# Performance work log

Measured on AMD Instinct MI355X. Metric: run time of the kernel, lower is better.

## Reference

```python
"""Two layers of a hybrid decoder trunk: parallel NSA-style sparse attention and Hawk/Griffin RG-LRU mixers,
merged by per-channel sigmoid gates, followed by a squared-ReLU MLP.

Inputs:  x (BATCH, SEQ, D_MODEL) float32 plus per-layer parameters stacked on a leading DEPTH axis.
Output:  (BATCH, SEQ, D_MODEL) float32.
"""
import jax, jax.numpy as jnp
from jax import lax
import numpy as np

D_MODEL = 1024
BATCH = 4
SEQ = 4096
DEPTH = 2

N_HEADS_A = 8
HEAD_DIM = 64
N_KV_GROUPS = 2
Q_PER_GROUP = N_HEADS_A // N_KV_GROUPS
D_ATTN = N_HEADS_A * HEAD_DIM
D_KV = N_KV_GROUPS * HEAD_DIM
CMP_BLOCK = 32
CMP_STRIDE = 16
CMP_HIDDEN = 256
SLC_BLOCK = 64
N_SELECT = 16
N_LOCAL = 2
WINDOW = 512
Q_CHUNK = 128
ATTN_SCALE = HEAD_DIM ** -0.5
NEG = -1e30
FORCE_SCORE = 1e4
D_RNN = D_MODEL
N_RNN_BLOCKS = 16
RNN_BLOCK = D_RNN // N_RNN_BLOCKS
CONV_WIDTH = 4
LRU_C = 8.0
D_FF = 4 * D_MODEL
EPS = 1e-6

IN_SIZES = (D_ATTN, D_KV, D_KV, D_KV, D_KV, D_KV, D_KV, N_HEADS_A * 3, D_RNN, D_RNN, D_MODEL, D_MODEL)
IN_SPLITS = tuple(int(v) for v in np.cumsum(IN_SIZES)[:-1])
D_IN = int(sum(IN_SIZES))


def rms_norm(x, w):
    xf = x.astype(jnp.float32)
    var = jnp.mean(xf * xf, axis=-1, keepdims=True)
    return (xf * lax.rsqrt(var + EPS) * w.astype(jnp.float32)).astype(x.dtype)


def masked_softmax(s, mask):
    s = jnp.where(mask, s.astype(jnp.float32), NEG)
    m = jnp.max(s, axis=-1, keepdims=True)
    e = jnp.where(mask, jnp.exp(s - m), 0.0)
    return e / jnp.maximum(jnp.sum(e, axis=-1, keepdims=True), 1e-20)


def compress_blocks(k, pos, w1, w2):
    """k: (B,S,G,dh) -> compressed keys (B,G,NC,dh); blocks of CMP_BLOCK with stride CMP_STRIDE."""
    B, S = k.shape[0], k.shape[1]
    kb = k.reshape(B, S // CMP_STRIDE, CMP_STRIDE, N_KV_GROUPS, HEAD_DIM)
    blocks = jnp.concatenate([kb[:, :-1], kb[:, 1:]], axis=2) + pos[:, None, :]
    nc = blocks.shape[1]
    flat = blocks.transpose(0, 1, 3, 2, 4).reshape(B, nc, N_KV_GROUPS, CMP_BLOCK * HEAD_DIM)
    c = jax.nn.gelu(flat @ w1) @ w2
    return c.transpose(0, 2, 1, 3)


def nsa_attention(q, k_cmp, v_cmp, k_slc, v_slc, k_win, v_win, gates, pos_k, pos_v, ck_w1, ck_w2, cv_w1, cv_w2):
    """q: (B,S,H,dh); k_*/v_*: (B,S,G,dh); gates: (B,S,H,3) in (0,1). Returns (B,S,D_ATTN)."""
    B, S = q.shape[0], q.shape[1]
    G, R, dh = N_KV_GROUPS, Q_PER_GROUP, HEAD_DIM
    nb = S // SLC_BLOCK
    nc = S // CMP_STRIDE - 1
    nqb = S // Q_CHUNK
    k_sel = min(N_SELECT, nb)
    r_s = SLC_BLOCK // CMP_STRIDE
    r_c = CMP_BLOCK // CMP_STRIDE
    off = r_s + r_c - 2

    qh = q.reshape(B, S, G, R, dh).transpose(0, 2, 3, 1, 4)
    gh = gates.reshape(B, S, G, R, 3).transpose(0, 2, 3, 1, 4)
    kc = compress_blocks(k_cmp, pos_k, ck_w1, ck_w2)
    vc = compress_blocks(v_cmp, pos_v, cv_w1, cv_w2)
    ks_blk = k_slc.transpose(0, 2, 1, 3).reshape(B, G, nb, SLC_BLOCK, dh)
    vs_blk = v_slc.transpose(0, 2, 1, 3).reshape(B, G, nb, SLC_BLOCK, dh)
    pad_w = ((0, 0), (0, 0), (WINDOW, 0), (0, 0))
    kw_pad = jnp.pad(k_win.transpose(0, 2, 1, 3), pad_w)
    vw_pad = jnp.pad(v_win.transpose(0, 2, 1, 3), pad_w)
    cmp_end = jnp.arange(nc) * CMP_STRIDE + CMP_BLOCK - 1
    blk = jnp.arange(nb)
    gather = jax.vmap(jax.vmap(lambda blocks, ix: blocks[ix]))

    def chunk(qb):
        t0 = qb * Q_CHUNK
        qc = lax.dynamic_slice_in_dim(qh, t0, Q_CHUNK, axis=3)
        gc = lax.dynamic_slice_in_dim(gh, t0, Q_CHUNK, axis=3)
        tpos = t0 + jnp.arange(Q_CHUNK)
        s = jnp.einsum('bgrcd,bgnd->bgrcn', qc, kc) * ATTN_SCALE
        p_cmp = masked_softmax(s, cmp_end[None, :] <= tpos[:, None])
        o_cmp = jnp.einsum('bgrcn,bgnd->bgrcd', p_cmp, vc.astype(jnp.float32))
        ps = jnp.pad(p_cmp.sum(axis=2), ((0, 0), (0, 0), (0, 0), (off, 0)))
        imp = 0.0
        for m in range(r_s):
            for n in range(r_c):
                st = off - m - n
                imp = imp + ps[..., st:st + r_s * (nb - 1) + 1:r_s]
        cur = tpos // SLC_BLOCK
        valid_b = blk[None, :] <= cur[:, None]
        forced = (blk[None, :] == 0) | (blk[None, :] > cur[:, None] - N_LOCAL)
        score = jnp.where(valid_b, jnp.where(forced, FORCE_SCORE, imp), NEG)
        top_s, idx = lax.top_k(score, k_sel)
        sel_ok = top_s > NEG / 2
        ksel = gather(ks_blk, idx).reshape(B, G, Q_CHUNK, k_sel * SLC_BLOCK, dh)
        vsel = gather(vs_blk, idx).reshape(B, G, Q_CHUNK, k_sel * SLC_BLOCK, dh)
        kpos = idx[..., None] * SLC_BLOCK + jnp.arange(SLC_BLOCK)
        m_slc = (sel_ok[..., None] & (kpos <= tpos[:, None, None])).reshape(B, G, 1, Q_CHUNK, k_sel * SLC_BLOCK)
        s = jnp.einsum('bgrcd,bgcnd->bgrcn', qc, ksel) * ATTN_SCALE
        o_slc = jnp.einsum('bgrcn,bgcnd->bgrcd', masked_softmax(s, m_slc), vsel.astype(jnp.float32))
        kw = lax.dynamic_slice_in_dim(kw_pad, t0, Q_CHUNK + WINDOW, axis=2)
        vw = lax.dynamic_slice_in_dim(vw_pad, t0, Q_CHUNK + WINDOW, axis=2)
        kpos_w = t0 - WINDOW + jnp.arange(Q_CHUNK + WINDOW)
        diff = tpos[:, None] - kpos_w[None, :]
        m_win = (diff >= 0) & (diff < WINDOW) & (kpos_w[None, :] >= 0)
        s = jnp.einsum('bgrcd,bgnd->bgrcn', qc, kw) * ATTN_SCALE
        o_win = jnp.einsum('bgrcn,bgnd->bgrcd', masked_softmax(s, m_win), vw.astype(jnp.float32))
        out = gc[..., 0:1] * o_cmp + gc[..., 1:2] * o_slc + gc[..., 2:3] * o_win
        return out.astype(q.dtype)

    res = lax.map(chunk, jnp.arange(nqb))
    return res.transpose(1, 0, 4, 2, 3, 5).reshape(B, S, D_ATTN)


def rg_lru_branch(xr, gate, conv_w, conv_b, w_a, b_a, w_i, b_i, lam):
    """Griffin recurrent block: causal conv(4) -> RG-LRU, times GeLU gate branch. (B,S,D_RNN)."""
    B, S = xr.shape[0], xr.shape[1]
    xp = jnp.pad(xr, ((0, 0), (CONV_WIDTH - 1, 0), (0, 0)))
    xc = conv_b
    for i in range(CONV_WIDTH):
        xc = xc + xp[:, i:i + S] * conv_w[i]
    xb = xc.reshape(B, S, N_RNN_BLOCKS, RNN_BLOCK)
    r = jax.nn.sigmoid(jnp.einsum('bshi,hij->bshj', xb, w_a).reshape(B, S, D_RNN) + b_a)
    ig = jax.nn.sigmoid(jnp.einsum('bshi,hij->bshj', xb, w_i).reshape(B, S, D_RNN) + b_i)
    log_a = -LRU_C * r.astype(jnp.float32) * jax.nn.softplus(-lam.astype(jnp.float32))
    a = jnp.exp(log_a)
    bt = jnp.sqrt(-jnp.expm1(2.0 * log_a)) * (ig * xc).astype(jnp.float32)

    def combine(lhs, rhs):
        a1, b1 = lhs
        a2, b2 = rhs
        return a1 * a2, a2 * b1 + b2

    _, h = lax.associative_scan(combine, (a, bt), axis=1)
    return h.astype(xr.dtype) * jax.nn.gelu(gate)


def setup_inputs(seed: int = 0) -> dict:
    key = jax.random.key(seed)
    ks = jax.random.split(key, 24)
    f32 = jnp.float32

    def nrm(k, shape, fan_in):
        return jax.random.normal(k, shape, f32) * (fan_in ** -0.5)

    a_c = jax.random.uniform(ks[17], (DEPTH, D_RNN), f32, 0.9, 0.999)
    s_l = a_c ** (1.0 / LRU_C)
    lam = jnp.log(s_l) - jnp.log1p(-s_l)
    return {
        "x": jax.random.normal(ks[0], (BATCH, SEQ, D_MODEL), f32),
        "norm1_w": 1.0 + 0.02 * jax.random.normal(ks[1], (DEPTH, D_MODEL), f32),
        "w_in": nrm(ks[2], (DEPTH, D_MODEL, D_IN), D_MODEL),
        "cmp_pos_k": 0.1 * jax.random.normal(ks[3], (DEPTH, CMP_BLOCK, HEAD_DIM), f32),
        "cmp_pos_v": 0.1 * jax.random.normal(ks[4], (DEPTH, CMP_BLOCK, HEAD_DIM), f32),
        "cmp_k_w1": nrm(ks[5], (DEPTH, CMP_BLOCK * HEAD_DIM, CMP_HIDDEN), CMP_BLOCK * HEAD_DIM),
        "cmp_k_w2": nrm(ks[6], (DEPTH, CMP_HIDDEN, HEAD_DIM), CMP_HIDDEN),
        "cmp_v_w1": nrm(ks[7], (DEPTH, CMP_BLOCK * HEAD_DIM, CMP_HIDDEN), CMP_BLOCK * HEAD_DIM),
        "cmp_v_w2": nrm(ks[8], (DEPTH, CMP_HIDDEN, HEAD_DIM), CMP_HIDDEN),
        "conv_w": nrm(ks[9], (DEPTH, CONV_WIDTH, D_RNN), CONV_WIDTH),
        "conv_b": 0.01 * jax.random.normal(ks[10], (DEPTH, D_RNN), f32),
        "lru_w_a": nrm(ks[11], (DEPTH, N_RNN_BLOCKS, RNN_BLOCK, RNN_BLOCK), RNN_BLOCK),
        "lru_b_a": 0.01 * jax.random.normal(ks[12], (DEPTH, D_RNN), f32),
        "lru_w_i": nrm(ks[13], (DEPTH, N_RNN_BLOCKS, RNN_BLOCK, RNN_BLOCK), RNN_BLOCK),
        "lru_b_i": 0.01 * jax.random.normal(ks[14], (DEPTH, D_RNN), f32),
        "lru_lambda": lam,
        "w_up_attn": nrm(ks[15], (DEPTH, D_ATTN, D_MODEL), D_ATTN),
        "w_up_rnn": nrm(ks[16], (DEPTH, D_RNN, D_MODEL), D_RNN),
        "w_out": nrm(ks[18], (DEPTH, D_MODEL, D_MODEL), D_MODEL),
        "norm2_w": 1.0 + 0.02 * jax.random.normal(ks[19], (DEPTH, D_MODEL), f32),
        "mlp_w1": nrm(ks[20], (DEPTH, D_MODEL, D_FF), D_MODEL),
        "mlp_w2": nrm(ks[21], (DEPTH, D_FF, D_MODEL), D_FF),
        "final_norm_w": 1.0 + 0.02 * jax.random.normal(ks[22], (D_MODEL,), f32),
    }


def reference(x, norm1_w, w_in, cmp_pos_k, cmp_pos_v, cmp_k_w1, cmp_k_w2, cmp_v_w1, cmp_v_w2,
              conv_w, conv_b, lru_w_a, lru_b_a, lru_w_i, lru_b_i, lru_lambda,
              w_up_attn, w_up_rnn, w_out, norm2_w, mlp_w1, mlp_w2, final_norm_w):
    B, S = x.shape[0], x.shape[1]
    for l in range(DEPTH):
        xn = rms_norm(x, norm1_w[l])
        z = xn @ w_in[l]
        (q, k_c, v_c, k_s, v_s, k_w, v_w, g_nsa, xr, gr, g_a, g_b) = jnp.split(z, IN_SPLITS, axis=-1)
        kv_shape = (B, S, N_KV_GROUPS, HEAD_DIM)
        attn = nsa_attention(
            q.reshape(B, S, N_HEADS_A, HEAD_DIM),
            k_c.reshape(kv_shape), v_c.reshape(kv_shape),
            k_s.reshape(kv_shape), v_s.reshape(kv_shape),
            k_w.reshape(kv_shape), v_w.reshape(kv_shape),
            jax.nn.sigmoid(g_nsa).reshape(B, S, N_HEADS_A, 3),
            cmp_pos_k[l], cmp_pos_v[l], cmp_k_w1[l], cmp_k_w2[l], cmp_v_w1[l], cmp_v_w2[l])
        rnn = rg_lru_branch(xr, gr, conv_w[l], conv_b[l], lru_w_a[l], lru_b_a[l],
                            lru_w_i[l], lru_b_i[l], lru_lambda[l])
        merged = jax.nn.sigmoid(g_a) * (attn @ w_up_attn[l]) + jax.nn.sigmoid(g_b) * (rnn @ w_up_rnn[l])
        x = x + merged @ w_out[l]
        hn = rms_norm(x, norm2_w[l])
        x = x + jnp.square(jax.nn.relu(hn @ mlp_w1[l])) @ mlp_w2[l]
    return rms_norm(x, final_norm_w)
```

## Files before the change

kernel.hip:

```cpp
#include <hip/hip_runtime.h>
#include <hip/hip_cooperative_groups.h>
#include <cstdio>
#include <cstdint>
namespace cg = cooperative_groups;
namespace pg8 {
#define PG8_LAS __attribute__((address_space(3)))
typedef unsigned short bf16_t;
typedef short bf16x8 __attribute__((ext_vector_type(8)));
typedef float f32x4 __attribute__((ext_vector_type(4)));
typedef unsigned u32x4 __attribute__((ext_vector_type(4)));
constexpr int BM = 256, BK = 64, HALF = 128, HTB = HALF * BK * 2  , STAGE_BYTES = 8 * HTB, NXCD = 8, WGM = 8;

__host__ __device__ __forceinline__ int lds_byte(int r, int c) { const int st = (r >> 4) * 2 + (c >> 5), rr = r & 15, cc = c & 31, ob = rr * 64 + cc * 2; return st * 1024 + (ob ^ (((ob >> 9) & 1) << 5)); }
__host__ __device__ __forceinline__ void stage_rc(int b, int& R, int& C) { const int st = b / 1024, sb = b % 1024, swz = sb ^ (((sb >> 9) & 1) << 5); R = (st >> 1) * 16 + swz / 64; C = (st & 1) * 32 + (swz % 64) / 2; }
__host__ __device__ __forceinline__ int perm32(int rho) { const int n = rho >> 4, i = rho & 15; return 8 * (i >> 2) + 4 * n + (i & 3); }

struct Unit { int pm, pn; };
struct Gemm { const bf16_t* A; const bf16_t* Bt; int M, N, K, lda; };

struct StaticOrder {
    int nM, nN, nwg, G, c;
    __host__ __device__ void init(int M, int N, int G_, int c_) { nM = M / BM; nN = N / BM; nwg = nM * nN; G = G_; c = c_; }
    __host__ __device__ bool next(int i, Unit& u) const {
        const long L = (long)i * G + c; if (L >= nwg) return false;
// ... 107 lines not shown
                for (int m = 0; m < 4; ++m)
#pragma unroll
                    for (int n = 0; n < 2; ++n) acc[a][b][m][n] = (f32x4){0.f, 0.f, 0.f, 0.f};
        cur = nxt; cA = nA; cB = nB; ++ui;
        if constexpr (ALIGN_EPI) { if (wr == 1) PG8_BAR; }
    }
    PG8_WAIT_V(0);
    if constexpr (!ALIGN_EPI) { if (wr == 0) PG8_BAR; }
    PG8_BAR;
    if constexpr (Epi::AFTER_DRAIN) { E.fused(acc, cur, wr, wc, fr, fq, lds, wid, lane); S.done(cur); }
#undef PG8_SA
#undef PG8_SB
#undef PG8_STAGE
#undef PG8_LDA
#undef PG8_LDB
#undef PG8_MMA
#undef PG8_WAIT_V
#undef PG8_WAIT_L
#undef PG8_BAR
#undef PG8_SCHED
}
}
using pg8::bf16_t; using pg8::bf16x8; using pg8::f32x4; using pg8::u32x4;
typedef float f32x16 __attribute__((ext_vector_type(16)));
typedef unsigned u32x2 __attribute__((ext_vector_type(2)));
typedef short s16x4 __attribute__((ext_vector_type(4)));

constexpr int BATCH = 4, SEQ = 4096, DM = 1024, TOK = BATCH * SEQ, DEPTH = 2, DFF = 4096;
constexpr int LDZ = 5376, NIN = 5632, DIN = 5400;
constexpr int ZQ = 0, ZKC = 512, ZVC = 640, ZKS = 768, ZVS = 896, ZKW = 1024, ZVW = 1152, ZXR = 1280, ZGR = 2304, ZGA = 3328, ZGB = 4352;
constexpr float EPSN = 1e-6f;
constexpr float QSCALE = 0.125f * 1.4426950408889634f;
constexpr int NTHREADS = 512;
constexpr int LDS_BYTES = 147456;

constexpr size_t MiB = 1u << 20;
constexpr size_t W_IN = 0, W_UPA = 11 * MiB, W_UPR = 12 * MiB, W_OUT = 14 * MiB, W_1 = 16 * MiB, W_2 = 24 * MiB, W_CK1 = 32 * MiB, W_CV1 = 33 * MiB,
                 W_CK2 = 34 * MiB, W_CV2 = 34 * MiB + 32768, W_A = 34 * MiB + 65536, W_I = 34 * MiB + 65536 + 131072;
constexpr size_t WS_W = 0, WS_Z = 36 * MiB, WS_XB = 204 * MiB, WS_GN = 236 * MiB, WS_SSQ = 238 * MiB, WS_KC = 243 * MiB, WS_VCT = 243 * MiB + 262144,
                 WS_VT = 244 * MiB, WS_AGG = 252 * MiB, WS_END = 254 * MiB;

struct Args { const float* in[23]; float* out; unsigned char* ws; };
typedef const __attribute__((address_space(4))) Args* ArgsP;
__device__ __forceinline__ int tid_now(int wave_s) { int t; asm volatile("v_mbcnt_lo_u32_b32 %0, -1, 0\n\tv_mbcnt_hi_u32_b32 %0, -1, %0\n\tv_lshl_add_u32 %0, %1, 6, %0" : "=&v"(t) : "s"(wave_s)); return t; }
__device__ __forceinline__ Args load_args() {
    Args r{};
#if defined(__HIP_DEVICE_COMPILE__)
    ArgsP p = (ArgsP)__builtin_amdgcn_kernarg_segment_ptr(); asm volatile("" : "+s"(p));
#pragma unroll
    for (int i = 0; i < 23; ++i) r.in[i] = p->in[i];
    r.out = p->out; r.ws = p->ws;
#endif
    return r;
}

__device__ __forceinline__ unsigned f2bf(float f) { unsigned u = __builtin_bit_cast(unsigned, f); return (u + 0x7fffu + ((u >> 16) & 1u)) >> 16; }
__device__ __forceinline__ unsigned pk2(float lo, float hi) { return pg8::cvt_pk_bf16(lo, hi); }
__device__ __forceinline__ float bf2f(unsigned short v) { return __builtin_bit_cast(float, (unsigned)v << 16); }
__device__ __forceinline__ float bflo(unsigned v) { return __builtin_bit_cast(float, v << 16); }
__device__ __forceinline__ float bfhi(unsigned v) { return __builtin_bit_cast(float, v & 0xffff0000u); }
__device__ __forceinline__ float sigmoidf_(float x) { return 1.0f / (1.0f + __expf(-x)); }
__device__ __forceinline__ float gelu_tanh(float x) {
    const float y = 0.7978845608028654f * (x + 0.044715f * x * x * x);
    const float e = __expf(2.0f * y);
    const float th = 1.0f - 2.0f / (e + 1.0f);
    return 0.5f * x * (1.0f + th);
// ... 317 lines not shown
        d[0] = bflo(v.x); d[1] = bfhi(v.x); d[2] = bflo(v.y); d[3] = bfhi(v.y); d[4] = bflo(v.z); d[5] = bfhi(v.z); d[6] = bflo(v.w); d[7] = bfhi(v.w);
    }
    __syncthreads();
    {
        const int ch = tid & 63, tg = tid >> 6, cg_ = h * 64 + ch;
        const float* cw = a.in[9] + (size_t)l * 4 * DM + cg_;
        const float w0 = cw[0], w1 = cw[DM], w2 = cw[2 * DM], w3 = cw[3 * DM], cb = a.in[10][l * DM + cg_];
#pragma unroll
        for (int k = 0; k < 8; ++k) {
            const int tok = tg * 8 + k;
            float xc = cb;
            xc += XRf[(tok + 0) * 64 + ch] * w0; xc += XRf[(tok + 1) * 64 + ch] * w1; xc += XRf[(tok + 2) * 64 + ch] * w2; xc += XRf[(tok + 3) * 64 + ch] * w3;
            XC[tok * 65 + ch] = xc; XCB[tok * 72 + ch] = (bf16_t)f2bf(xc);
        }
    }
    __syncthreads();
    {
        const bf16_t* WA = (const bf16_t*)(a.ws + WS_W + W_A) + h * 4096;
        const bf16_t* WI = (const bf16_t*)(a.ws + WS_W + W_I) + h * 4096;
#pragma unroll
        for (int q = 0; q < 2; ++q) {
            const int pr = 2 * wid + q, mt = pr >> 2, nt = pr & 3;
            f32x4 ca = {0.f, 0.f, 0.f, 0.f}, ci = {0.f, 0.f, 0.f, 0.f};
#pragma unroll
            for (int ks = 0; ks < 2; ++ks) {
                const bf16x8 af = *(const bf16x8*)(XCB + (16 * mt + fr) * 72 + 32 * ks + 8 * fq);
                const bf16x8 ba = *(const bf16x8*)(WA + (16 * nt + fr) * 64 + 32 * ks + 8 * fq);
                const bf16x8 bi = *(const bf16x8*)(WI + (16 * nt + fr) * 64 + 32 * ks + 8 * fq);
                ca = __builtin_amdgcn_mfma_f32_16x16x32_bf16(af, ba, ca, 0, 0, 0);
                ci = __builtin_amdgcn_mfma_f32_16x16x32_bf16(af, bi, ci, 0, 0, 0);
            }
            const int j = 16 * nt + fr, cg_ = h * 64 + j;
            const float ba_ = a.in[12][l * DM + cg_], bi_ = a.in[14][l * DM + cg_], lam = a.in[15][l * DM + cg_];
            const float sp = log1pf(expf(-lam));
#pragma unroll
            for (int e = 0; e < 4; ++e) {
                const int tok = 16 * mt + 4 * fq + e;
                const float r = sigmoidf_(ca[e] + ba_), ig = sigmoidf_(ci[e] + bi_);
                const float log_a = -8.0f * r * sp;
                const float av = expf(log_a);
                const float bt = sqrtf(-expm1f(2.0f * log_a)) * (ig * XC[tok * 65 + j]);
                AA[tok * 65 + j] = av; BB[tok * 65 + j] = bt;
            }
        }
    }
    __syncthreads();
    const int ch = tid & 63, sg = tid >> 6;
    float av[8], bv[8];
    {
        float A = 1.f, H = 0.f;
#pragma unroll
        for (int k = 0; k < 8; ++k) { av[k] = AA[(sg * 8 + k) * 65 + ch]; bv[k] = BB[(sg * 8 + k) * 65 + ch]; H = av[k] * H + bv[k]; A *= av[k]; }
        SEGA[sg * 64 + ch] = A; SEGH[sg * 64 + ch] = H;
    }
    float* AGG = (float*)(a.ws + WS_AGG);
    if (PASS == 2 && tid < 64) {
        float Hc = 0.f;
        for (int cc = 0; cc < c; ++cc) { const float2 ah = *(const float2*)(AGG + ((size_t)(b * 64 + cc) * DM + h * 64 + tid) * 2); Hc = ah.x * Hc + ah.y; }
        CAR[tid] = Hc;
    }
    __syncthreads();
    if (PASS == 1) {
        if (tid < 64) {
            float Ac = 1.f, Hc = 0.f;
#pragma unroll
            for (int s = 0; s < 8; ++s) { const float sa = SEGA[s * 64 + tid]; Hc = sa * Hc + SEGH[s * 64 + tid]; Ac *= sa; }
            float2 o; o.x = Ac; o.y = Hc;
            *(float2*)(AGG + ((size_t)(b * 64 + c) * DM + h * 64 + tid) * 2) = o;
        }
    } else {
        float H = CAR[ch];
        for (int s = 0; s < sg; ++s) H = SEGA[s * 64 + ch] * H + SEGH[s * 64 + ch];
        bf16_t* gp = Z + (size_t)(b * SEQ + c * 64 + sg * 8) * LDZ + ZGR + h * 64 + ch;
#pragma unroll
        for (int k = 0; k < 8; ++k) {
            H = av[k] * H + bv[k];
            const float gate = bf2f(gp[(size_t)k * LDZ]);
            gp[(size_t)k * LDZ] = (bf16_t)f2bf(H * gelu_tanh(gate));
        }
    }
    __syncthreads();
}

constexpr int AL_K = 0, AL_V = 18432, AL_PS = 36864, AL_IMP = 103424, AL_SEL = 119808;
constexpr int PSLD = 260;
constexpr float NEGF = -1e30f;

template <int MODE>
__device__ __forceinline__ void attn_tile(const unsigned char* Kt, const unsigned char* Vt, const bf16x8 (&qr)[4], int lo, int hi, float& m, float& l, float inv,
                                          f32x16& o0, f32x16& o1, float* psrow, int lane) {
    const int r = lane & 31, hh = lane >> 5;
    f32x16 p[2];
#pragma unroll
    for (int kt = 0; kt < 2; ++kt) {
        f32x16 acc = {};
#pragma unroll
        for (int s = 0; s < 4; ++s) {
            const bf16x8 kf = *(const bf16x8*)(Kt + (32 * kt + r) * 144 + (16 * s + 8 * hh) * 2);
            acc = __builtin_amdgcn_mfma_f32_32x32x16_bf16(kf, qr[s], acc, 0, 0, 0);
        }
        p[kt] = acc;
        __builtin_amdgcn_sched_barrier(0);
    }
    const bool full = __all((lo <= 0) && (hi >= 63));
    if (!full) {
        const int lo2 = lo - 4 * hh, hi2 = hi - 4 * hh;
#pragma unroll
        for (int kt = 0; kt < 2; ++kt)
#pragma unroll
            for (int rg = 0; rg < 16; ++rg) { const int kc = 32 * kt + (rg & 3) + 8 * (rg >> 2); if (kc < lo2 || kc > hi2) p[kt][rg] = NEGF; }
    }
    float mn = m;
    if (MODE != 1) {
        float tm = NEGF;
#pragma unroll
        for (int kt = 0; kt < 2; ++kt)
#pragma unroll
            for (int rg = 0; rg < 16; ++rg) tm = fmaxf(tm, p[kt][rg]);
        tm = fmaxf(tm, __shfl_xor(tm, 32));
        mn = fmaxf(m, tm);
        const float alpha = __builtin_amdgcn_exp2f(m - mn);
        l *= alpha;
        if (MODE == 2) { o0 = o0 * alpha; o1 = o1 * alpha; }
        m = mn;
    }
    float sum = 0.f;
#pragma unroll
    for (int kt = 0; kt < 2; ++kt)
#pragma unroll
        for (int rg = 0; rg < 16; ++rg) {
            const float s = p[kt][rg];
            float e = (s > -1e29f) ? __builtin_amdgcn_exp2f(s - mn) : 0.f;
            if (MODE == 1) e *= inv;
            p[kt][rg] = e; sum += e;
        }
    if (MODE != 1) l += sum;
    if (MODE == 0) return;
    if (MODE == 1) {
        float* psrow2 = psrow + 4 * hh;
#pragma unroll
        for (int kt = 0; kt < 2; ++kt)
#pragma unroll
            for (int rg = 0; rg < 16; ++rg) {
                float v = p[kt][rg]; v += __shfl_xor(v, 1); v += __shfl_xor(v, 2);
                if ((lane & 3) == 0) psrow2[32 * kt + (rg & 3) + 8 * (rg >> 2)] = v;
            }
    }
#pragma unroll
    for (int s = 0; s < 4; ++s) {
        const int kt = s >> 1, rb = 8 * (s & 1);
        u32x4 pw;
        pw.x = pk2(p[kt][rb + 0], p[kt][rb + 1]); pw.y = pk2(p[kt][rb + 2], p[kt][rb + 3]); pw.z = pk2(p[kt][rb + 4], p[kt][rb + 5]); pw.w = pk2(p[kt][rb + 6], p[kt][rb + 7]);
        const bf16x8 pf = __builtin_bit_cast(bf16x8, pw);
#pragma unroll
        for (int dt = 0; dt < 2; ++dt) {
            const unsigned char* vp = Vt + (32 * dt + r) * 144 + (16 * s + 4 * hh) * 2;
            const u32x2 v0 = *(const u32x2*)vp, v1 = *(const u32x2*)(vp + 16);
            u32x4 vw; vw.x = v0.x; vw.y = v0.y; vw.z = v1.x; vw.w = v1.y;
            const bf16x8 vf = __builtin_bit_cast(bf16x8, vw);
            if (dt == 0) o0 = __builtin_amdgcn_mfma_f32_32x32x16_bf16(vf, pf, o0, 0, 0, 0);
            else o1 = __builtin_amdgcn_mfma_f32_32x32x16_bf16(vf, pf, o1, 0, 0, 0);
        }
        __builtin_amdgcn_sched_barrier(0);
    }
}

__device__ __forceinline__ void attn_unit(const Args& a, int b, int g, int qt, unsigned char* lds, int tid) {
    const int wid = tid >> 6, lane = tid & 63, hh = lane >> 5;
    const int tokl = (lane & 31) >> 2, head = lane & 3, ti = 8 * wid + tokl, t0 = 64 * qt, t = t0 + ti;
    bf16_t* Z = (bf16_t*)(a.ws + WS_Z);
    const bf16_t* KC = (const bf16_t*)(a.ws + WS_KC) + (size_t)((b * 2 + g) * 256) * 64;
    const bf16_t* VCT = (const bf16_t*)(a.ws + WS_VCT) + (size_t)((b * 2 + g) * 64) * 256;
    const bf16_t* VTs = (const bf16_t*)(a.ws + WS_VT) + ((size_t)((b * 2 + 0) * 2 + g) * 64) * SEQ;
    const bf16_t* VTw = (const bf16_t*)(a.ws + WS_VT) + ((size_t)((b * 2 + 1) * 2 + g) * 64) * SEQ;
    const bf16_t* Zb = Z + (size_t)b * SEQ * LDZ;
    float* PS = (float*)(lds + AL_PS); float* IMP = (float*)(lds + AL_IMP); unsigned long long* SEL = (unsigned long long*)(lds + AL_SEL);
    bf16_t* qrow = Z + (size_t)(b * SEQ + t) * LDZ + ZQ + (g * 4 + head) * 64;
    bf16x8 qr[4];
#pragma unroll
    for (int s = 0; s < 4; ++s) qr[s] = *(const bf16x8*)(qrow + 16 * s + 8 * hh);
    const float* gn = (const float*)(a.ws + WS_GN) + (size_t)(b * SEQ + t) * 32 + (g * 4 + head) * 3;
    const float g0 = gn[0], g1 = gn[1], g2 = gn[2];
    f32x16 out0 = {}, out1 = {};
    const int srow = tid >> 3, sch = tid & 7;
    const int sdst = srow * 144 + sch * 16;
    u32x4 kreg, vreg;
#define ST_STORE(buf) do { *(u32x4*)(lds + AL_K + (buf) * 9216 + sdst) = kreg; *(u32x4*)(lds + AL_V + (buf) * 9216 + sdst) = vreg; } while (0)

    const int nct = (4 * qt + 66) >> 6;
    const int nmax = (t >= 31) ? ((t - 31) >> 4) : -1;
    float m = NEGF, l = 0.f; f32x16 o0 = {}, o1 = {};
#define CMP_LOAD(c) do { kreg = *(const u32x4*)(KC + (size_t)((c) * 64 + srow) * 64 + sch * 8); vreg = *(const u32x4*)(VCT + (size_t)srow * 256 + (c) * 64 + sch * 8); } while (0)
    CMP_LOAD(0); ST_STORE(0); __syncthreads();
    for (int c = 0; c < nct; ++c) {
        if (c + 1 < nct) CMP_LOAD(c + 1);
        attn_tile<0>(lds + AL_K + (c & 1) * 9216, lds + AL_V + (c & 1) * 9216, qr, 0, nmax - 64 * c, m, l, 0.f, o0, o1, nullptr, lane);
        if (c + 1 < nct) ST_STORE((c + 1) & 1);
        __syncthreads();
    }
    {
        const float lt = l + __shfl_xor(l, 32);
        const float inv = lt > 0.f ? 1.0f / lt : 0.f;
        CMP_LOAD(0); ST_STORE(0); __syncthreads();
        for (int c = 0; c < nct; ++c) {
            if (c + 1 < nct) CMP_LOAD(c + 1);
            attn_tile<1>(lds + AL_K + (c & 1) * 9216, lds + AL_V + (c & 1) * 9216, qr, 0, nmax - 64 * c, m, l, inv, o0, o1, PS + ti * PSLD + 64 * c, lane);
            if (c + 1 < nct) ST_STORE((c + 1) & 1);
            __syncthreads();
        }
        out0 = o0 * g0; out1 = o1 * g0;
    }
    if (qt < 16) {
        if (tid < 64) SEL[tid] = (qt == 63) ? ~0ull : ((1ull << (qt + 1)) - 1ull);
    } else {
#pragma unroll 1
        for (int k = 0; k < 8; ++k) {
            const int tk = 8 * wid + k; const float* pr = PS + tk * PSLD; const int j = lane;
            float v = 0.f;
            if (j >= 1 && j <= qt) { const float p0 = pr[4 * j], p1 = pr[4 * j - 1], p2 = pr[4 * j - 2], p3 = pr[4 * j - 3], p4 = pr[4 * j - 4];
                v = ((((((p0 + p1) + p1) + p2) + p2) + p3) + p3) + p4; }
            IMP[tk * 64 + j] = v;
        }
        __syncthreads();
#pragma unroll 1
        for (int k = 0; k < 8; ++k) {
            const int tk = 8 * wid + k; const int j = lane; const float mine = IMP[tk * 64 + j];
            int cnt = 0;
            for (int jj = 1; jj <= qt - 2; ++jj) { const float v = IMP[tk * 64 + jj]; cnt += ((v > mine) || (v == mine && jj < j)) ? 1 : 0; }
            const bool sel = (j >= 1 && j <= qt - 2 && cnt < 13) || j == 0 || j == qt - 1 || j == qt;
            const unsigned long long mk = __ballot(sel);
            if (lane == 0) SEL[tk] = mk;
        }
    }
    __syncthreads();
    const unsigned long long mysel = SEL[ti];
    unsigned long long wsel = mysel;
#pragma unroll
    for (int o = 4; o < 32; o <<= 1) wsel |= __shfl_xor(wsel, o);
    wsel = __builtin_amdgcn_readfirstlane((unsigned)wsel) | ((unsigned long long)__builtin_amdgcn_readfirstlane((unsigned)(wsel >> 32)) << 32);

#define KV_LOAD(KOFF, VTp, j) do { kreg = *(const u32x4*)(Zb + (size_t)((j) * 64 + srow) * LDZ + (KOFF) + g * 64 + sch * 8); vreg = *(const u32x4*)((VTp) + (size_t)srow * SEQ + (j) * 64 + sch * 8); } while (0)
    {
        m = NEGF; l = 0.f; o0 = (f32x16){}; o1 = (f32x16){};
        const int j0 = qt >= 8 ? qt - 8 : 0, nj = qt - j0 + 1;
        KV_LOAD(ZKW, VTw, j0); ST_STORE(0); __syncthreads();
        for (int i = 0; i < nj; ++i) {
            const int j = j0 + i;
            if (i + 1 < nj) KV_LOAD(ZKW, VTw, j + 1);
            const int lo = (j == qt - 8) ? ti + 1 : 0, hi = (j == qt) ? ti : 63;
            attn_tile<2>(lds + AL_K + (i & 1) * 9216, lds + AL_V + (i & 1) * 9216, qr, lo, hi, m, l, 0.f, o0, o1, nullptr, lane);
            if (i + 1 < nj) ST_STORE((i + 1) & 1);
            __syncthreads();
        }
        const float lt = l + __shfl_xor(l, 32);
        const float sc = lt > 0.f ? g2 / lt : 0.f;
        out0 += o0 * sc; out1 += o1 * sc;
    }
    {
        m = NEGF; l = 0.f; o0 = (f32x16){}; o1 = (f32x16){};
        const int nj = qt + 1;
        KV_LOAD(ZKS, VTs, 0); ST_STORE(0); __syncthreads();
        for (int j = 0; j < nj; ++j) {
            if (j + 1 < nj) KV_LOAD(ZKS, VTs, j + 1);
            if ((wsel >> j) & 1ull) {
                const int hi = ((mysel >> j) & 1ull) ? ((j == qt) ? ti : 63) : -1;
                attn_tile<2>(lds + AL_K + (j & 1) * 9216, lds + AL_V + (j & 1) * 9216, qr, 0, hi, m, l, 0.f, o0, o1, nullptr, lane);
            }
            if (j + 1 < nj) ST_STORE((j + 1) & 1);
            __syncthreads();
        }
        const float lt = l + __shfl_xor(l, 32);
        const float sc = lt > 0.f ? g1 / lt : 0.f;
        out0 += o0 * sc; out1 += o1 * sc;
    }
#pragma unroll
    for (int rg = 0; rg < 4; ++rg) {
        u32x2 w0; w0.x = pk2(out0[4 * rg], out0[4 * rg + 1]); w0.y = pk2(out0[4 * rg + 2], out0[4 * rg + 3]);
        *(u32x2*)(qrow + 8 * rg + 4 * hh) = w0;
        u32x2 w1; w1.x = pk2(out1[4 * rg], out1[4 * rg + 1]); w1.y = pk2(out1[4 * rg + 2], out1[4 * rg + 3]);
        *(u32x2*)(qrow + 32 + 8 * rg + 4 * hh) = w1;
    }
#undef ST_STORE
#undef CMP_LOAD
#undef KV_LOAD
}

__global__ void __launch_bounds__(NTHREADS, 2) nsa_fwd(Args a_unused) {
    extern __shared__ __attribute__((aligned(16))) unsigned char lds[];
    cg::grid_group grid = cg::this_grid();
    const int G = gridDim.x, bid = blockIdx.x;
    const int wave_s = __builtin_amdgcn_readfirstlane(threadIdx.x >> 6);
#define TIDS() const int tid = tid_now(wave_s), lane = tid & 63, wave = __builtin_amdgcn_readfirstlane(tid >> 6), gw = bid * 8 + wave, ngw = G * 8; (void)lane; (void)gw; (void)ngw
    PG8_LAS unsigned char* lds3 = (PG8_LAS unsigned char*)lds;
#define ZP(a) ((bf16_t*)((a).ws + WS_Z))
#define XBP(a) ((bf16_t*)((a).ws + WS_XB))
#define SSQP(a) ((float*)((a).ws + WS_SSQ))
#define WP(a) ((a).ws + WS_W)
#pragma unroll 1
    for (int l = 0; l < DEPTH; ++l) {
        { TIDS(); const Args a = load_args(); phase_weights(a, l, lds, gw, ngw, wave, lane); }
        if (l == 0) { TIDS(); const Args a = load_args(); phase_x0(a, gw, ngw, lane); }
        grid.sync();
        {
            const Args a = load_args();
            pg8::Gemm gm{XBP(a), (const bf16_t*)(WP(a) + W_IN), TOK, NIN, DM, DM}; pg8::StaticOrder S; S.init(TOK, NIN, G, bid);
            fill_rtab(S, SSQP(a) + (size_t)(2 * l) * TOK * 16, (float*)(lds + RTAB_OFF), tid_now(wave_s));
            EpiIn E{ZP(a), (float*)(a.ws + WS_GN), (const float*)(lds + RTAB_OFF), 0};
            pg8::gemm_phase<EpiIn, pg8::StaticOrder, true, true>(lds3, gm, S, E, tid_now(wave_s));
        }
        grid.sync();
        { TIDS(); const Args a = load_args(); for (int it = bid; it < 1024; it += G) vt_item(a, it, lds, tid); }
        { TIDS(); const Args a = load_args(); for (int it = bid; it < 256; it += G) cmp_item(a, l, it, lds, tid); }
        { TIDS(); const Args a = load_args(); for (int it = bid; it < 4096; it += G) rnn_item<1>(a, l, it, lds, tid); }
        grid.sync();
        { TIDS(); const Args a = load_args(); for (int it = bid; it < 4096; it += G) rnn_item<2>(a, l, it, lds, tid); }
        {
            TIDS(); const Args a = load_args();
#pragma unroll 1
            for (int u = bid * 2; u < 512; u += G * 2) {
#pragma unroll 1
                for (int h2 = 0; h2 < 2; ++h2) {
                    const int bg = u >> 6, s = (u & 63) >> 1;
                    attn_unit(a, bg >> 1, bg & 1, h2 ? s : 63 - s, lds, tid);
                }
            }
        }
        grid.sync();
        {
            const Args a = load_args();
            pg8::Gemm gm{ZP(a) + ZQ, (const bf16_t*)(WP(a) + W_UPA), TOK, DM, 512, LDZ}; pg8::StaticOrder S; S.init(TOK, DM, G, bid);
            EpiUp<0> E{ZP(a)};
            pg8::gemm_phase<EpiUp<0>, pg8::StaticOrder, true, true>(lds3, gm, S, E, tid_now(wave_s));
        }
        {
            const Args a = load_args();
            pg8::Gemm gm{ZP(a) + ZGR, (const bf16_t*)(WP(a) + W_UPR), TOK, DM, DM, LDZ}; pg8::StaticOrder S; S.init(TOK, DM, G, bid);
            EpiUp<1> E{ZP(a)};
            pg8::gemm_phase<EpiUp<1>, pg8::StaticOrder, true, true>(lds3, gm, S, E, tid_now(wave_s));
        }
        grid.sync();
        {
            const Args a = load_args();
            pg8::Gemm gm{ZP(a) + ZXR, (const bf16_t*)(WP(a) + W_OUT), TOK, DM, DM, LDZ}; pg8::StaticOrder S; S.init(TOK, DM, G, bid);
            EpiRes E{a.out, XBP(a), SSQP(a) + (size_t)(2 * l + 1) * TOK * 16};
            pg8::gemm_phase<EpiRes, pg8::StaticOrder, true, true>(lds3, gm, S, E, tid_now(wave_s));
        }
        grid.sync();
        {
            const Args a = load_args();
            pg8::Gemm gm{XBP(a), (const bf16_t*)(WP(a) + W_1), TOK, DFF, DM, DM}; pg8::StaticOrder S; S.init(TOK, DFF, G, bid);
            fill_rtab(S, SSQP(a) + (size_t)(2 * l + 1) * TOK * 16, (float*)(lds + RTAB_OFF), tid_now(wave_s));
            EpiMlpUp E{ZP(a), (const float*)(lds + RTAB_OFF), 0};
            pg8::gemm_phase<EpiMlpUp, pg8::StaticOrder, true, true>(lds3, gm, S, E, tid_now(wave_s));
        }
        grid.sync();
        {
            const Args a = load_args();
            pg8::Gemm gm{ZP(a), (const bf16_t*)(WP(a) + W_2), TOK, DM, DFF, DFF}; pg8::StaticOrder S; S.init(TOK, DM, G, bid);
            EpiRes E{a.out, XBP(a), SSQP(a) + (size_t)(2 * l + 2) * TOK * 16};
            pg8::gemm_phase<EpiRes, pg8::StaticOrder, true, true>(lds3, gm, S, E, tid_now(wave_s));
        }
        grid.sync();
    }
    { TIDS(); const Args a = load_args(); phase_final(a, gw, ngw, lane); }
}

extern "C" void kernel_launch(void* const* d_in, const int* in_sizes, int n_in, void* d_out, int out_size, void* d_ws, size_t ws_size, hipStream_t stream) {
    static int grid = 0;
    if (grid == 0) {
        int dev = 0, cus = 0, per_cu = 0;
        hipGetDevice(&dev);
        hipDeviceGetAttribute(&cus, hipDeviceAttributeMultiprocessorCount, dev);
        hipFuncSetAttribute((const void*)nsa_fwd, hipFuncAttributeMaxDynamicSharedMemorySize, LDS_BYTES);
        hipOccupancyMaxActiveBlocksPerMultiprocessor(&per_cu, (const void*)nsa_fwd, NTHREADS, LDS_BYTES);
        if (per_cu < 1) per_cu = 1;
        grid = cus * per_cu;
        if (n_in != 23 || ws_size < WS_END) fprintf(stderr, "kernel_launch: unexpected n_in %d / ws %zu\n", n_in, ws_size);
        fprintf(stderr, "kernel_launch: grid %d (cus %d x %d)\n", grid, cus, per_cu);
    }
    Args a{};
    for (int i = 0; i < 23; ++i) a.in[i] = (const float*)d_in[i];
    a.out = (float*)d_out; a.ws = (unsigned char*)d_ws;
    void* args[] = {&a};
    hipError_t e = hipLaunchCooperativeKernel((const void*)nsa_fwd, dim3(grid), dim3(NTHREADS), args, LDS_BYTES, stream);
    if (e != hipSuccess) fprintf(stderr, "cooperative launch failed: %s (grid %d)\n", hipGetErrorString(e), grid);
}
```

Measured before the change: 2.965 ms.

## Micro-optimize RG-LRU gate math, attention tile masking and register pressure

Replaces the RG-LRU sigmoid/exp/expm1 with fast intrinsics plus a short Taylor series for small arguments. In the attention tile it drops the sched barriers and takes a precomputed key-mask flag, so unmasked tiles skip the compare-select. It also splits the max and sum reductions into two chains, skips rescaling the output when alpha is 1, and uses DPP for the row reductions. Pointer arithmetic becomes 32-bit byte offsets, and scalar ids are pinned in SGPRs to reduce VGPR pressure. REP macros (default 1) are added for timing probes, and the fast math may slightly change precision.

```diff
diff --git a/kernel.hip b/kernel.hip
--- a/kernel.hip
+++ b/kernel.hip
@@ -163,6 +163,12 @@
 constexpr float EPSN = 1e-6f;
 constexpr float QSCALE = 0.125f * 1.4426950408889634f;
 constexpr int NTHREADS = 512;
+#ifndef REP_P0
+#define REP_P0 1
+#endif
+#ifndef REP_P2
+#define REP_P2 1
+#endif
 constexpr int LDS_BYTES = 147456;
 
 constexpr size_t MiB = 1u << 20;
@@ -546,14 +552,17 @@
             }
             const int j = 16 * nt + fr, cg_ = h * 64 + j;
             const float ba_ = a.in[12][l * DM + cg_], bi_ = a.in[14][l * DM + cg_], lam = a.in[15][l * DM + cg_];
-            const float sp = log1pf(expf(-lam));
+            const float sp8 = -8.0f * log1pf(expf(-lam));
 #pragma unroll
             for (int e = 0; e < 4; ++e) {
                 const int tok = 16 * mt + 4 * fq + e;
-                const float r = sigmoidf_(ca[e] + ba_), ig = sigmoidf_(ci[e] + bi_);
-                const float log_a = -8.0f * r * sp;
-                const float av = expf(log_a);
-                const float bt = sqrtf(-expm1f(2.0f * log_a)) * (ig * XC[tok * 65 + j]);
+                const float r = __builtin_amdgcn_rcpf(1.0f + __expf(-(ca[e] + ba_))), ig = __builtin_amdgcn_rcpf(1.0f + __expf(-(ci[e] + bi_)));
+                const float log_a = r * sp8;
+                const float av = __expf(log_a);
+                const float x2 = 2.0f * log_a;
+                const float ser = -x2 * (1.0f + x2 * (0.5f + x2 * (0.16666667f + x2 * 0.041666668f)));
+                const float om = (x2 > -0.0625f) ? ser : (1.0f - __expf(x2));
+                const float bt = __builtin_amdgcn_sqrtf(om) * (ig * XC[tok * 65 + j]);
                 AA[tok * 65 + j] = av; BB[tok * 65 + j] = bt;
             }
         }
@@ -600,8 +609,11 @@
 constexpr int PSLD = 260;
 constexpr float NEGF = -1e30f;
 
+__device__ __forceinline__ float dpp_xor1(float v) { return __builtin_bit_cast(float, __builtin_amdgcn_mov_dpp(__builtin_bit_cast(int, v), 0xB1, 0xF, 0xF, true)); }
+__device__ __forceinline__ float dpp_xor2(float v) { return __builtin_bit_cast(float, __builtin_amdgcn_mov_dpp(__builtin_bit_cast(int, v), 0x4E, 0xF, 0xF, true)); }
+__device__ __forceinline__ float swap32(float v) { auto r = __builtin_amdgcn_permlane32_swap(__builtin_bit_cast(unsigned, v), __builtin_bit_cast(unsigned, v), false, false); return __builtin_bit_cast(float, (unsigned)r[0]) ; }
 template <int MODE>
-__device__ __forceinline__ void attn_tile(const unsigned char* Kt, const unsigned char* Vt, const bf16x8 (&qr)[4], int lo, int hi, float& m, float& l, float inv,
+__device__ __forceinline__ void attn_tile(const unsigned char* Kt, const unsigned char* Vt, const bf16x8 (&qr)[4], bool keymask, int lo, int hi, bool rowon, float& m, float& l, float inv,
                                           f32x16& o0, f32x16& o1, float* psrow, int lane) {
     const int r = lane & 31, hh = lane >> 5;
     f32x16 p[2];
@@ -614,10 +626,8 @@
             acc = __builtin_amdgcn_mfma_f32_32x32x16_bf16(kf, qr[s], acc, 0, 0, 0);
         }
         p[kt] = acc;
-        __builtin_amdgcn_sched_barrier(0);
-    }
-    const bool full = __all((lo <= 0) && (hi >= 63));
-    if (!full) {
+    }
+    if (keymask) {
         const int lo2 = lo - 4 * hh, hi2 = hi - 4 * hh;
 #pragma unroll
         for (int kt = 0; kt < 2; ++kt)
@@ -626,29 +636,39 @@
     }
     float mn = m;
     if (MODE != 1) {
-        float tm = NEGF;
-#pragma unroll
-        for (int kt = 0; kt < 2; ++kt)
-#pragma unroll
-            for (int rg = 0; rg < 16; ++rg) tm = fmaxf(tm, p[kt][rg]);
+        float t0 = fmaxf(p[0][0], p[1][0]), t1 = fmaxf(p[0][1], p[1][1]);
+#pragma unroll
+        for (int rg = 2; rg < 16; rg += 2) { t0 = fmaxf(t0, fmaxf(p[0][rg], p[1][rg])); t1 = fmaxf(t1, fmaxf(p[0][rg + 1], p[1][rg + 1])); }
+        float tm = fmaxf(t0, t1);
+        if (!rowon) tm = NEGF;
         tm = fmaxf(tm, __shfl_xor(tm, 32));
         mn = fmaxf(m, tm);
         const float alpha = __builtin_amdgcn_exp2f(m - mn);
         l *= alpha;
-        if (MODE == 2) { o0 = o0 * alpha; o1 = o1 * alpha; }
+        if (MODE == 2) { if (!__all(alpha == 1.0f)) { o0 = o0 * alpha; o1 = o1 * alpha; } }
         m = mn;
     }
-    float sum = 0.f;
-#pragma unroll
-    for (int kt = 0; kt < 2; ++kt)
-#pragma unroll
-        for (int rg = 0; rg < 16; ++rg) {
-            const float s = p[kt][rg];
-            float e = (s > -1e29f) ? __builtin_amdgcn_exp2f(s - mn) : 0.f;
-            if (MODE == 1) e *= inv;
-            p[kt][rg] = e; sum += e;
-        }
-    if (MODE != 1) l += sum;
+    const float mexp = rowon ? mn : 1e30f;
+    float sum0 = 0.f, sum1 = 0.f;
+    if (keymask) {
+#pragma unroll
+        for (int kt = 0; kt < 2; ++kt)
+#pragma unroll
+            for (int rg = 0; rg < 16; ++rg) {
+                const float s = p[kt][rg];
+                const float e = (s > -1e29f) ? __builtin_amdgcn_exp2f(s - mexp) : 0.f;
+                p[kt][rg] = e; if (rg & 1) sum1 += e; else sum0 += e;
+            }
+    } else {
+#pragma unroll
+        for (int kt = 0; kt < 2; ++kt)
+#pragma unroll
+            for (int rg = 0; rg < 16; ++rg) {
+                const float e = __builtin_amdgcn_exp2f(p[kt][rg] - mexp);
+                p[kt][rg] = e; if (rg & 1) sum1 += e; else sum0 += e;
+            }
+    }
+    if (MODE != 1) l += sum0 + sum1;
     if (MODE == 0) return;
     if (MODE == 1) {
         float* psrow2 = psrow + 4 * hh;
@@ -656,7 +676,8 @@
         for (int kt = 0; kt < 2; ++kt)
 #pragma unroll
             for (int rg = 0; rg < 16; ++rg) {
-                float v = p[kt][rg]; v += __shfl_xor(v, 1); v += __shfl_xor(v, 2);
+                const float e = p[kt][rg] * inv; p[kt][rg] = e;
+                float v = e; v += dpp_xor1(v); v += dpp_xor2(v);
                 if ((lane & 3) == 0) psrow2[32 * kt + (rg & 3) + 8 * (rg >> 2)] = v;
             }
     }
@@ -675,40 +696,41 @@
             if (dt == 0) o0 = __builtin_amdgcn_mfma_f32_32x32x16_bf16(vf, pf, o0, 0, 0, 0);
             else o1 = __builtin_amdgcn_mfma_f32_32x32x16_bf16(vf, pf, o1, 0, 0, 0);
         }
-        __builtin_amdgcn_sched_barrier(0);
     }
 }
 
 __device__ __forceinline__ void attn_unit(const Args& a, int b, int g, int qt, unsigned char* lds, int tid) {
     const int wid = tid >> 6, lane = tid & 63, hh = lane >> 5;
     const int tokl = (lane & 31) >> 2, head = lane & 3, ti = 8 * wid + tokl, t0 = 64 * qt, t = t0 + ti;
-    bf16_t* Z = (bf16_t*)(a.ws + WS_Z);
-    const bf16_t* KC = (const bf16_t*)(a.ws + WS_KC) + (size_t)((b * 2 + g) * 256) * 64;
-    const bf16_t* VCT = (const bf16_t*)(a.ws + WS_VCT) + (size_t)((b * 2 + g) * 64) * 256;
-    const bf16_t* VTs = (const bf16_t*)(a.ws + WS_VT) + ((size_t)((b * 2 + 0) * 2 + g) * 64) * SEQ;
-    const bf16_t* VTw = (const bf16_t*)(a.ws + WS_VT) + ((size_t)((b * 2 + 1) * 2 + g) * 64) * SEQ;
-    const bf16_t* Zb = Z + (size_t)b * SEQ * LDZ;
+    const unsigned char* zb = a.ws + WS_Z + (size_t)b * SEQ * LDZ * 2 + (size_t)g * 128;
+    const unsigned char* kcb = a.ws + WS_KC + (size_t)((b * 2 + g) * 256) * 128;
+    const unsigned char* vcb = a.ws + WS_VCT + (size_t)((b * 2 + g) * 64) * 512;
+    const unsigned char* vtsb = a.ws + WS_VT + ((size_t)((b * 2 + 0) * 2 + g) * 64) * SEQ * 2;
+    const unsigned char* vtwb = a.ws + WS_VT + ((size_t)((b * 2 + 1) * 2 + g) * 64) * SEQ * 2;
     float* PS = (float*)(lds + AL_PS); float* IMP = (float*)(lds + AL_IMP); unsigned long long* SEL = (unsigned long long*)(lds + AL_SEL);
-    bf16_t* qrow = Z + (size_t)(b * SEQ + t) * LDZ + ZQ + (g * 4 + head) * 64;
+    unsigned char* qrow = a.ws + WS_Z + ((size_t)(b * SEQ + t) * LDZ + ZQ + (g * 4 + head) * 64) * 2;
     bf16x8 qr[4];
 #pragma unroll
-    for (int s = 0; s < 4; ++s) qr[s] = *(const bf16x8*)(qrow + 16 * s + 8 * hh);
-    const float* gn = (const float*)(a.ws + WS_GN) + (size_t)(b * SEQ + t) * 32 + (g * 4 + head) * 3;
-    const float g0 = gn[0], g1 = gn[1], g2 = gn[2];
+    for (int s = 0; s < 4; ++s) qr[s] = *(const bf16x8*)(qrow + (16 * s + 8 * hh) * 2);
+    float g0, g1, g2;
+    { const float* gn = (const float*)(a.ws + WS_GN) + (size_t)(b * SEQ + t) * 32 + (g * 4 + head) * 3; g0 = gn[0]; g1 = gn[1]; g2 = gn[2]; }
     f32x16 out0 = {}, out1 = {};
     const int srow = tid >> 3, sch = tid & 7;
-    const int sdst = srow * 144 + sch * 16;
+    const unsigned sdst = srow * 144 + sch * 16;
+    const unsigned zoff = (unsigned)srow * (LDZ * 2) + sch * 16;
+    const unsigned vtoff = (unsigned)srow * (SEQ * 2) + sch * 16;
     u32x4 kreg, vreg;
 #define ST_STORE(buf) do { *(u32x4*)(lds + AL_K + (buf) * 9216 + sdst) = kreg; *(u32x4*)(lds + AL_V + (buf) * 9216 + sdst) = vreg; } while (0)
 
     const int nct = (4 * qt + 66) >> 6;
     const int nmax = (t >= 31) ? ((t - 31) >> 4) : -1;
     float m = NEGF, l = 0.f; f32x16 o0 = {}, o1 = {};
-#define CMP_LOAD(c) do { kreg = *(const u32x4*)(KC + (size_t)((c) * 64 + srow) * 64 + sch * 8); vreg = *(const u32x4*)(VCT + (size_t)srow * 256 + (c) * 64 + sch * 8); } while (0)
+#define CMP_LOAD(c) do { kreg = *(const u32x4*)(kcb + (unsigned)((c) * 8192 + srow * 128 + sch * 16)); vreg = *(const u32x4*)(vcb + (unsigned)(srow * 512 + (c) * 128 + sch * 16)); } while (0)
     CMP_LOAD(0); ST_STORE(0); __syncthreads();
     for (int c = 0; c < nct; ++c) {
         if (c + 1 < nct) CMP_LOAD(c + 1);
-        attn_tile<0>(lds + AL_K + (c & 1) * 9216, lds + AL_V + (c & 1) * 9216, qr, 0, nmax - 64 * c, m, l, 0.f, o0, o1, nullptr, lane);
+        const int hi = nmax - 64 * c;
+        attn_tile<0>(lds + AL_K + (c & 1) * 9216, lds + AL_V + (c & 1) * 9216, qr, !__all(hi >= 63), 0, hi, true, m, l, 0.f, o0, o1, nullptr, lane);
         if (c + 1 < nct) ST_STORE((c + 1) & 1);
         __syncthreads();
     }
@@ -718,7 +740,8 @@
         CMP_LOAD(0); ST_STORE(0); __syncthreads();
         for (int c = 0; c < nct; ++c) {
             if (c + 1 < nct) CMP_LOAD(c + 1);
-            attn_tile<1>(lds + AL_K + (c & 1) * 9216, lds + AL_V + (c & 1) * 9216, qr, 0, nmax - 64 * c, m, l, inv, o0, o1, PS + ti * PSLD + 64 * c, lane);
+            const int hi = nmax - 64 * c;
+            attn_tile<1>(lds + AL_K + (c & 1) * 9216, lds + AL_V + (c & 1) * 9216, qr, !__all(hi >= 63), 0, hi, true, m, l, inv, o0, o1, PS + ti * PSLD + 64 * c, lane);
             if (c + 1 < nct) ST_STORE((c + 1) & 1);
             __syncthreads();
         }
@@ -748,21 +771,21 @@
     }
     __syncthreads();
     const unsigned long long mysel = SEL[ti];
-    unsigned long long wsel = mysel;
-#pragma unroll
-    for (int o = 4; o < 32; o <<= 1) wsel |= __shfl_xor(wsel, o);
-    wsel = __builtin_amdgcn_readfirstlane((unsigned)wsel) | ((unsigned long long)__builtin_amdgcn_readfirstlane((unsigned)(wsel >> 32)) << 32);
-
-#define KV_LOAD(KOFF, VTp, j) do { kreg = *(const u32x4*)(Zb + (size_t)((j) * 64 + srow) * LDZ + (KOFF) + g * 64 + sch * 8); vreg = *(const u32x4*)((VTp) + (size_t)srow * SEQ + (j) * 64 + sch * 8); } while (0)
+    unsigned wlo = (unsigned)mysel, whi = (unsigned)(mysel >> 32);
+#pragma unroll
+    for (int o = 4; o < 32; o <<= 1) { wlo |= __shfl_xor(wlo, o); whi |= __shfl_xor(whi, o); }
+    const unsigned long long wsel = (unsigned long long)__builtin_amdgcn_readfirstlane(wlo) | ((unsigned long long)__builtin_amdgcn_readfirstlane(whi) << 32);
+
+#define KV_LOAD(KOFF, vtb, j) do { kreg = *(const u32x4*)(zb + ((unsigned)(j) * (64u * LDZ * 2u) + zoff + (KOFF) * 2u)); vreg = *(const u32x4*)((vtb) + ((unsigned)(j) * 128u + vtoff)); } while (0)
     {
         m = NEGF; l = 0.f; o0 = (f32x16){}; o1 = (f32x16){};
         const int j0 = qt >= 8 ? qt - 8 : 0, nj = qt - j0 + 1;
-        KV_LOAD(ZKW, VTw, j0); ST_STORE(0); __syncthreads();
+        KV_LOAD(ZKW, vtwb, j0); ST_STORE(0); __syncthreads();
         for (int i = 0; i < nj; ++i) {
             const int j = j0 + i;
-            if (i + 1 < nj) KV_LOAD(ZKW, VTw, j + 1);
+            if (i + 1 < nj) KV_LOAD(ZKW, vtwb, j + 1);
             const int lo = (j == qt - 8) ? ti + 1 : 0, hi = (j == qt) ? ti : 63;
-            attn_tile<2>(lds + AL_K + (i & 1) * 9216, lds + AL_V + (i & 1) * 9216, qr, lo, hi, m, l, 0.f, o0, o1, nullptr, lane);
+            attn_tile<2>(lds + AL_K + (i & 1) * 9216, lds + AL_V + (i & 1) * 9216, qr, (j == qt - 8) || (j == qt), lo, hi, true, m, l, 0.f, o0, o1, nullptr, lane);
             if (i + 1 < nj) ST_STORE((i + 1) & 1);
             __syncthreads();
         }
@@ -773,13 +796,11 @@
     {
         m = NEGF; l = 0.f; o0 = (f32x16){}; o1 = (f32x16){};
         const int nj = qt + 1;
-        KV_LOAD(ZKS, VTs, 0); ST_STORE(0); __syncthreads();
+        KV_LOAD(ZKS, vtsb, 0); ST_STORE(0); __syncthreads();
         for (int j = 0; j < nj; ++j) {
-            if (j + 1 < nj) KV_LOAD(ZKS, VTs, j + 1);
-            if ((wsel >> j) & 1ull) {
-                const int hi = ((mysel >> j) & 1ull) ? ((j == qt) ? ti : 63) : -1;
-                attn_tile<2>(lds + AL_K + (j & 1) * 9216, lds + AL_V + (j & 1) * 9216, qr, 0, hi, m, l, 0.f, o0, o1, nullptr, lane);
-            }
+            if (j + 1 < nj) KV_LOAD(ZKS, vtsb, j + 1);
+            if ((wsel >> j) & 1ull)
+                attn_tile<2>(lds + AL_K + (j & 1) * 9216, lds + AL_V + (j & 1) * 9216, qr, j == qt, 0, ti, ((mysel >> j) & 1ull) != 0ull, m, l, 0.f, o0, o1, nullptr, lane);
             if (j + 1 < nj) ST_STORE((j + 1) & 1);
             __syncthreads();
         }
@@ -790,9 +811,9 @@
 #pragma unroll
     for (int rg = 0; rg < 4; ++rg) {
         u32x2 w0; w0.x = pk2(out0[4 * rg], out0[4 * rg + 1]); w0.y = pk2(out0[4 * rg + 2], out0[4 * rg + 3]);
-        *(u32x2*)(qrow + 8 * rg + 4 * hh) = w0;
+        *(u32x2*)(qrow + (8 * rg + 4 * hh) * 2) = w0;
         u32x2 w1; w1.x = pk2(out1[4 * rg], out1[4 * rg + 1]); w1.y = pk2(out1[4 * rg + 2], out1[4 * rg + 3]);
-        *(u32x2*)(qrow + 32 + 8 * rg + 4 * hh) = w1;
+        *(u32x2*)(qrow + (32 + 8 * rg + 4 * hh) * 2) = w1;
     }
 #undef ST_STORE
 #undef CMP_LOAD
@@ -802,9 +823,10 @@
 __global__ void __launch_bounds__(NTHREADS, 2) nsa_fwd(Args a_unused) {
     extern __shared__ __attribute__((aligned(16))) unsigned char lds[];
     cg::grid_group grid = cg::this_grid();
-    const int G = gridDim.x, bid = blockIdx.x;
+    const int G0 = gridDim.x, bid0 = blockIdx.x;
     const int wave_s = __builtin_amdgcn_readfirstlane(threadIdx.x >> 6);
-#define TIDS() const int tid = tid_now(wave_s), lane = tid & 63, wave = __builtin_amdgcn_readfirstlane(tid >> 6), gw = bid * 8 + wave, ngw = G * 8; (void)lane; (void)gw; (void)ngw
+#define SIDS() int G = G0, bid = bid0; asm volatile("" : "+s"(G), "+s"(bid))
+#define TIDS() SIDS(); const int tid = tid_now(wave_s), lane = tid & 63, wave = __builtin_amdgcn_readfirstlane(tid >> 6), gw = bid * 8 + wave, ngw = G * 8; (void)lane; (void)gw; (void)ngw
     PG8_LAS unsigned char* lds3 = (PG8_LAS unsigned char*)lds;
 #define ZP(a) ((bf16_t*)((a).ws + WS_Z))
 #define XBP(a) ((bf16_t*)((a).ws + WS_XB))
@@ -812,56 +834,64 @@
 #define WP(a) ((a).ws + WS_W)
 #pragma unroll 1
     for (int l = 0; l < DEPTH; ++l) {
+#pragma unroll 1
+        for (int rep = 0; rep < REP_P0; ++rep)
         { TIDS(); const Args a = load_args(); phase_weights(a, l, lds, gw, ngw, wave, lane); }
         if (l == 0) { TIDS(); const Args a = load_args(); phase_x0(a, gw, ngw, lane); }
         grid.sync();
         {
-            const Args a = load_args();
+            SIDS(); const Args a = load_args();
             pg8::Gemm gm{XBP(a), (const bf16_t*)(WP(a) + W_IN), TOK, NIN, DM, DM}; pg8::StaticOrder S; S.init(TOK, NIN, G, bid);
             fill_rtab(S, SSQP(a) + (size_t)(2 * l) * TOK * 16, (float*)(lds + RTAB_OFF), tid_now(wave_s));
             EpiIn E{ZP(a), (float*)(a.ws + WS_GN), (const float*)(lds + RTAB_OFF), 0};
             pg8::gemm_phase<EpiIn, pg8::StaticOrder, true, true>(lds3, gm, S, E, tid_now(wave_s));
         }
         grid.sync();
+#pragma unroll 1
+        for (int rep = 0; rep < REP_P2; ++rep) {
         { TIDS(); const Args a = load_args(); for (int it = bid; it < 1024; it += G) vt_item(a, it, lds, tid); }
         { TIDS(); const Args a = load_args(); for (int it = bid; it < 256; it += G) cmp_item(a, l, it, lds, tid); }
         { TIDS(); const Args a = load_args(); for (int it = bid; it < 4096; it += G) rnn_item<1>(a, l, it, lds, tid); }
+        }
         grid.sync();
         { TIDS(); const Args a = load_args(); for (int it = bid; it < 4096; it += G) rnn_item<2>(a, l, it, lds, tid); }
         {
-            TIDS(); const Args a = load_args();
+            SIDS();
 #pragma unroll 1
             for (int u = bid * 2; u < 512; u += G * 2) {
 #pragma unroll 1
                 for (int h2 = 0; h2 < 2; ++h2) {
                     const int bg = u >> 6, s = (u & 63) >> 1;
-                    attn_unit(a, bg >> 1, bg & 1, h2 ? s : 63 - s, lds, tid);
+                    int b_ = bg >> 1, g_ = bg & 1, qt_ = h2 ? s : 63 - s;
+                    asm volatile("" : "+s"(b_), "+s"(g_), "+s"(qt_));
+                    const Args a = load_args();
+                    attn_unit(a, b_, g_, qt_, lds, tid_now(wave_s));
                 }
             }
         }
         grid.sync();
         {
-            const Args a = load_args();
+            SIDS(); const Args a = load_args();
             pg8::Gemm gm{ZP(a) + ZQ, (const bf16_t*)(WP(a) + W_UPA), TOK, DM, 512, LDZ}; pg8::StaticOrder S; S.init(TOK, DM, G, bid);
             EpiUp<0> E{ZP(a)};
             pg8::gemm_phase<EpiUp<0>, pg8::StaticOrder, true, true>(lds3, gm, S, E, tid_now(wave_s));
         }
         {
-            const Args a = load_args();
+            SIDS(); const Args a = load_args();
             pg8::Gemm gm{ZP(a) + ZGR, (const bf16_t*)(WP(a) + W_UPR), TOK, DM, DM, LDZ}; pg8::StaticOrder S; S.init(TOK, DM, G, bid);
             EpiUp<1> E{ZP(a)};
             pg8::gemm_phase<EpiUp<1>, pg8::StaticOrder, true, true>(lds3, gm, S, E, tid_now(wave_s));
         }
         grid.sync();
         {
-            const Args a = load_args();
+            SIDS(); const Args a = load_args();
             pg8::Gemm gm{ZP(a) + ZXR, (const bf16_t*)(WP(a) + W_OUT), TOK, DM, DM, LDZ}; pg8::StaticOrder S; S.init(TOK, DM, G, bid);
             EpiRes E{a.out, XBP(a), SSQP(a) + (size_t)(2 * l + 1) * TOK * 16};
             pg8::gemm_phase<EpiRes, pg8::StaticOrder, true, true>(lds3, gm, S, E, tid_now(wave_s));
         }
         grid.sync();
         {
-            const Args a = load_args();
+            SIDS(); const Args a = load_args();
             pg8::Gemm gm{XBP(a), (const bf16_t*)(WP(a) + W_1), TOK, DFF, DM, DM}; pg8::StaticOrder S; S.init(TOK, DFF, G, bid);
             fill_rtab(S, SSQP(a) + (size_t)(2 * l + 1) * TOK * 16, (float*)(lds + RTAB_OFF), tid_now(wave_s));
             EpiMlpUp E{ZP(a), (const float*)(lds + RTAB_OFF), 0};
@@ -869,7 +899,7 @@
         }
         grid.sync();
         {
-            const Args a = load_args();
+            SIDS(); const Args a = load_args();
             pg8::Gemm gm{ZP(a), (const bf16_t*)(WP(a) + W_2), TOK, DM, DFF, DFF}; pg8::StaticOrder S; S.init(TOK, DM, G, bid);
             EpiRes E{a.out, XBP(a), SSQP(a) + (size_t)(2 * l + 2) * TOK * 16};
             pg8::gemm_phase<EpiRes, pg8::StaticOrder, true, true>(lds3, gm, S, E, tid_now(wave_s));
```

Measured after the change: 2.744 ms. -7.4%, faster.
